# Kernel tuning notes

Measured on AMD Instinct MI355X. Metric: run time of the kernel, lower is better.

The kernel has to match this reference:

```python
"""One inference step (two layers) of a hybrid streaming encoder trunk.

Each layer: RMSNorm -> ONE combined input projection whose columns are split into
  [pooling channels (4 groups x 128) | short-conv B, C, v (3 x 512) | branch gates (2 x D)]
  branch A: multi-scale causal pooling mixer (trailing means over 2/4/8/16 positions minus
            the token, per-group linear map to D/4 each -> D wide, per-channel scale)
  branch B: short gated convolution y_b = W_b(B * dwconv3_causal(C * v)) -> D wide
  merge:    sigmoid(gate_a) * y_a + sigmoid(gate_b) * y_b, then ONE output projection, residual add
  then RMSNorm -> gated ConvFFN: up-projection (2F), causal depthwise width-3 conv,
            silu(gate) * value, down-projection, residual add.
One final RMSNorm.

Inputs:
  x_prompt  (BATCH, SEQ, D_MODEL)          first SEQ frames of new streams (positions 0..SEQ-1)
  x_sample  (DEC_BATCH, DEC_SEQ, D_MODEL)  next frames of running streams (positions PAST_LEN..)
  state_pool (DEPTH, DEC_BATCH, POOL_HIST, POOL_WIDTH)  last 15 pooling-input rows
  state_conv (DEPTH, DEC_BATCH, CONV_K-1, CONV_WIDTH)   last 2 rows of C*v (short-conv input)
  state_ffn  (DEPTH, DEC_BATCH, CONV_K-1, 2*D_FF)       last 2 up-projected FFN rows
  followed by the weights (leading DEPTH axis per layer).

Output tuple:
  (y_prompt   (BATCH, SEQ, D_MODEL),
   y_sample   (DEC_BATCH, DEC_SEQ, D_MODEL),
   pool_prompt (DEPTH, BATCH, POOL_HIST, POOL_WIDTH),
   conv_prompt (DEPTH, BATCH, CONV_K-1, CONV_WIDTH),
   ffn_prompt  (DEPTH, BATCH, CONV_K-1, 2*D_FF),
   pool_sample (DEPTH, DEC_BATCH, POOL_HIST, POOL_WIDTH),
   conv_sample (DEPTH, DEC_BATCH, CONV_K-1, CONV_WIDTH),
   ffn_sample  (DEPTH, DEC_BATCH, CONV_K-1, 2*D_FF))
"""
import jax, jax.numpy as jnp
from jax import lax

D_MODEL = 1024
BATCH = 8
SEQ = 4096
DEPTH = 2
DEC_BATCH = 16
DEC_SEQ = 64
PAST_LEN = 1024

POOL_WINDOWS = (2, 4, 8, 16)
POOL_GROUPS = 4
POOL_GROUP_DIM = 128
POOL_WIDTH = POOL_GROUPS * POOL_GROUP_DIM
POOL_OUT_GROUP = D_MODEL // POOL_GROUPS
POOL_HIST = max(POOL_WINDOWS) - 1
CONV_WIDTH = D_MODEL // 2
CONV_K = 3
N_BRANCH = 2
IN_WIDTH = POOL_WIDTH + 3 * CONV_WIDTH + N_BRANCH * D_MODEL
D_FF = 2816
EPS = 1e-6


def rmsnorm(x, g):
    xf = x.astype(jnp.float32)
    y = xf * lax.rsqrt(jnp.mean(xf * xf, axis=-1, keepdims=True) + EPS)
    return (y * g.astype(jnp.float32)).astype(x.dtype)


def causal_dwconv(u, buf, w):
    """u (B,S,C), buf (B,K-1,C) previous rows, w (K,C). Returns y (B,S,C), new buf."""
    S = u.shape[1]
    ext = jnp.concatenate([buf.astype(u.dtype), u], axis=1)
    y = sum(ext[:, k:k + S] * w[k] for k in range(CONV_K))
    return y, ext[:, -(CONV_K - 1):]


def pool_mixer(u, buf, pos, w_map, scale):
    """Multi-scale trailing-mean pooling minus identity.
    u (B,S,POOL_WIDTH), buf (B,POOL_HIST,POOL_WIDTH), pos (S,) absolute positions."""
    B, S, _ = u.shape
    ext = jnp.concatenate([buf.astype(u.dtype), u], axis=1)
    cs = jnp.cumsum(ext.astype(jnp.float32), axis=1)
    cs = jnp.pad(cs, ((0, 0), (1, 0), (0, 0)))
    outs = []
    for gi, win in enumerate(POOL_WINDOWS):
        sl = slice(gi * POOL_GROUP_DIM, (gi + 1) * POOL_GROUP_DIM)
        hi = cs[:, POOL_HIST + 1:POOL_HIST + 1 + S, sl]
        lo = cs[:, POOL_HIST + 1 - win:POOL_HIST + 1 - win + S, sl]
        cnt = jnp.minimum(win, pos + 1).astype(jnp.float32)[None, :, None]
        outs.append((hi - lo) / cnt)
    pooled = jnp.stack(outs, axis=2)
    mixed = (pooled - u.reshape(B, S, POOL_GROUPS, POOL_GROUP_DIM).astype(jnp.float32)).astype(u.dtype)
    y = jnp.einsum('bsgc,gcd->bsgd', mixed, w_map).reshape(B, S, D_MODEL)
    return y * scale, ext[:, -POOL_HIST:]


def layer(x, pool_buf, conv_buf, ffn_buf, pos, norm_mix_g, w_in, b_gate, w_pool_map,
          pool_scale, conv_w, w_conv_out, w_o, norm_ffn_g, w_up, ffn_conv_w, ffn_conv_b, w_down):
    h = rmsnorm(x, norm_mix_g)
    proj = jnp.einsum('bsd,de->bse', h, w_in)
    o = 0
    u_pool = proj[..., o:o + POOL_WIDTH]; o += POOL_WIDTH
    gb = proj[..., o:o + CONV_WIDTH]; o += CONV_WIDTH
    gc = proj[..., o:o + CONV_WIDTH]; o += CONV_WIDTH
    v = proj[..., o:o + CONV_WIDTH]; o += CONV_WIDTH
    gate_logits = proj[..., o:o + N_BRANCH * D_MODEL] + b_gate
    y_a, new_pool = pool_mixer(u_pool, pool_buf, pos, w_pool_map, pool_scale)
    cv, new_conv = causal_dwconv(gc * v, conv_buf, conv_w)
    y_b = jnp.einsum('bsc,cd->bsd', gb * cv, w_conv_out)
    gates = jax.nn.sigmoid(gate_logits.astype(jnp.float32)).astype(x.dtype)
    merged = gates[..., :D_MODEL] * y_a + gates[..., D_MODEL:] * y_b
    x = x + jnp.einsum('bsd,de->bse', merged, w_o)
    h = rmsnorm(x, norm_ffn_g)
    up = jnp.einsum('bsd,df->bsf', h, w_up)
    upc, new_ffn = causal_dwconv(up, ffn_buf, ffn_conv_w)
    upc = upc + ffn_conv_b
    act = jax.nn.silu(upc[..., D_FF:]) * upc[..., :D_FF]
    x = x + jnp.einsum('bsf,fd->bsd', act, w_down)
    return x, new_pool, new_conv, new_ffn


def setup_inputs(seed: int = 0) -> dict:
    key = jax.random.key(seed)
    ks = jax.random.split(key, 24)
    f32 = jnp.float32
    nrm = lambda k, shape, s: (jax.random.normal(k, shape, f32) * s)
    return {
        "x_prompt": nrm(ks[0], (BATCH, SEQ, D_MODEL), 1.0),
        "x_sample": nrm(ks[1], (DEC_BATCH, DEC_SEQ, D_MODEL), 1.0),
        "state_pool": nrm(ks[2], (DEPTH, DEC_BATCH, POOL_HIST, POOL_WIDTH), 1.0),
        "state_conv": nrm(ks[3], (DEPTH, DEC_BATCH, CONV_K - 1, CONV_WIDTH), 1.0),
        "state_ffn": nrm(ks[4], (DEPTH, DEC_BATCH, CONV_K - 1, 2 * D_FF), 1.0),
        "norm_mix_g": 1.0 + nrm(ks[5], (DEPTH, D_MODEL), 0.05),
        "w_in": nrm(ks[6], (DEPTH, D_MODEL, IN_WIDTH), D_MODEL ** -0.5),
        "b_gate": nrm(ks[7], (DEPTH, N_BRANCH * D_MODEL), 0.05),
        "w_pool_map": nrm(ks[8], (DEPTH, POOL_GROUPS, POOL_GROUP_DIM, POOL_OUT_GROUP), POOL_GROUP_DIM ** -0.5),
        "pool_scale": 1.0 + nrm(ks[9], (DEPTH, D_MODEL), 0.05),
        "conv_w": nrm(ks[10], (DEPTH, CONV_K, CONV_WIDTH), CONV_K ** -0.5),
        "w_conv_out": nrm(ks[11], (DEPTH, CONV_WIDTH, D_MODEL), CONV_WIDTH ** -0.5),
        "w_o": nrm(ks[12], (DEPTH, D_MODEL, D_MODEL), D_MODEL ** -0.5),
        "norm_ffn_g": 1.0 + nrm(ks[13], (DEPTH, D_MODEL), 0.05),
        "w_up": nrm(ks[14], (DEPTH, D_MODEL, 2 * D_FF), D_MODEL ** -0.5),
        "ffn_conv_w": nrm(ks[15], (DEPTH, CONV_K, 2 * D_FF), CONV_K ** -0.5),
        "ffn_conv_b": nrm(ks[16], (DEPTH, 2 * D_FF), 0.02),
        "w_down": nrm(ks[17], (DEPTH, D_FF, D_MODEL), D_FF ** -0.5),
        "final_norm_g": 1.0 + nrm(ks[18], (D_MODEL,), 0.05),
    }


def reference(x_prompt, x_sample, state_pool, state_conv, state_ffn, norm_mix_g, w_in, b_gate,
              w_pool_map, pool_scale, conv_w, w_conv_out, w_o, norm_ffn_g, w_up, ffn_conv_w,
              ffn_conv_b, w_down, final_norm_g):
    S_p = x_prompt.shape[1]
    S_s = x_sample.shape[1]
    pos_p = jnp.arange(S_p, dtype=jnp.int32)
    pos_s = PAST_LEN + jnp.arange(S_s, dtype=jnp.int32)
    zp_pool = jnp.zeros((x_prompt.shape[0], POOL_HIST, POOL_WIDTH), x_prompt.dtype)
    zp_conv = jnp.zeros((x_prompt.shape[0], CONV_K - 1, CONV_WIDTH), x_prompt.dtype)
    zp_ffn = jnp.zeros((x_prompt.shape[0], CONV_K - 1, 2 * D_FF), x_prompt.dtype)

    xp, xs = x_prompt, x_sample
    pp, cp, fp, ps, cs_, fs = [], [], [], [], [], []
    for l in range(DEPTH):
        params = (norm_mix_g[l], w_in[l], b_gate[l], w_pool_map[l], pool_scale[l], conv_w[l],
                  w_conv_out[l], w_o[l], norm_ffn_g[l], w_up[l], ffn_conv_w[l], ffn_conv_b[l], w_down[l])
        xp, a, b, c = layer(xp, zp_pool, zp_conv, zp_ffn, pos_p, *params)
        pp.append(a); cp.append(b); fp.append(c)
        xs, a, b, c = layer(xs, state_pool[l], state_conv[l], state_ffn[l], pos_s, *params)
        ps.append(a); cs_.append(b); fs.append(c)

    y_prompt = rmsnorm(xp, final_norm_g)
    y_sample = rmsnorm(xs, final_norm_g)
    return (y_prompt, y_sample, jnp.stack(pp), jnp.stack(cp), jnp.stack(fp),
            jnp.stack(ps), jnp.stack(cs_), jnp.stack(fs))
```

## Files before the change

kernel.hip:

```cpp
#include <hip/hip_runtime.h>
#include <hip/hip_cooperative_groups.h>
#include <cstdio>
#include <cstdint>
namespace cg = cooperative_groups;

namespace pg8 {
#define PG8_LAS __attribute__((address_space(3)))
typedef unsigned short bf16_t;
typedef short bf16x8 __attribute__((ext_vector_type(8)));
typedef float f32x4 __attribute__((ext_vector_type(4)));
typedef unsigned u32x4 __attribute__((ext_vector_type(4)));
constexpr int BM = 256, BK = 64, HALF = 128, HTB = HALF * BK * 2, STAGE_BYTES = 8 * HTB, NXCD = 8, WGM = 8;

__host__ __device__ __forceinline__ int lds_byte(int r, int c) { const int st = (r >> 4) * 2 + (c >> 5), rr = r & 15, cc = c & 31, ob = rr * 64 + cc * 2; return st * 1024 + (ob ^ (((ob >> 9) & 1) << 5)); }
__host__ __device__ __forceinline__ void stage_rc(int b, int& R, int& C) { const int st = b / 1024, sb = b % 1024, swz = sb ^ (((sb >> 9) & 1) << 5); R = (st >> 1) * 16 + swz / 64; C = (st & 1) * 32 + (swz % 64) / 2; }
__host__ __device__ __forceinline__ int perm32(int rho) { const int n = rho >> 4, i = rho & 15; return 8 * (i >> 2) + 4 * n + (i & 3); }

struct Unit { int pm, pn; };
struct Gemm { const bf16_t* A; const bf16_t* Bt; int M, N, K, lda, apn_shift, apn_bytes; };

struct StaticOrder {
    int nM, nN, nwg, G, c;
    __host__ __device__ void init(int M, int N, int G_, int c_) { nM = M / BM; nN = N / BM; nwg = nM * nN; G = G_; c = c_; }
    __host__ __device__ bool next(int i, Unit& u) const {
// ... 125 lines not shown
#undef PG8_WAIT_V
#undef PG8_WAIT_L
#undef PG8_BAR
#undef PG8_SCHED
}
}

typedef unsigned short bf16;
typedef float f32x4 __attribute__((ext_vector_type(4)));
typedef unsigned u32x4 __attribute__((ext_vector_type(4)));
typedef unsigned u32x2 __attribute__((ext_vector_type(2)));
#define LAS __attribute__((address_space(3)))

constexpr int D = 1024, MP = 32768, MS = 1024, M = MP + MS, NTILE = M / 256, NTP = MP / 256;
constexpr int INW = 4096, PW = 512, CW = 512, FF = 2816, FF2 = 5632;
constexpr float EPS = 1e-6f;
constexpr int NWAVES = 8, NTHR = 512;
constexpr int LDS_BYTES = 147456;
#ifndef PHMASK
#define PHMASK 0xFFFF
#endif
#ifndef PROBE
#define PROBE 0
#endif

constexpr size_t O_POOLP = (size_t)M * D;
constexpr size_t O_CONVP = O_POOLP + 2 * 8 * 15 * 512;
constexpr size_t O_FFNP = O_CONVP + 2 * 8 * 2 * 512;
constexpr size_t O_POOLS = O_FFNP + 2 * 8 * 2 * 5632;
constexpr size_t O_CONVS = O_POOLS + 2 * 16 * 15 * 512;
constexpr size_t O_FFNS = O_CONVS + 2 * 16 * 2 * 512;
constexpr size_t O_END = O_FFNS + 2 * 16 * 2 * 5632;

constexpr size_t MiB = 1u << 20;
constexpr size_t WS_SSQ = 1 * MiB;
constexpr size_t WS_W = 4 * MiB, W_LAYER = 28 * MiB;
constexpr size_t WO_IN = 0, WO_UP = 8 * MiB, WO_DN = 19 * MiB, WO_O = 24 * MiB + MiB / 2, WO_CO = 26 * MiB + MiB / 2, WO_MAP = 27 * MiB + MiB / 2;
constexpr size_t WS_XB = 60 * MiB;
constexpr size_t WS_ACTV = 126 * MiB;
constexpr size_t WS_UPOOL = WS_ACTV, WS_CVIN = WS_ACTV + 33 * MiB, WS_GB = WS_ACTV + 66 * MiB, WS_SA = WS_ACTV + 99 * MiB, WS_SB = WS_ACTV + 165 * MiB,
                 WS_MIXED = WS_ACTV + 231 * MiB, WS_GBCV = WS_ACTV + 264 * MiB, WS_MA = WS_ACTV;
constexpr size_t WS_ACT = WS_ACTV;
constexpr size_t WS_HALO = WS_ACTV + 182 * MiB;
constexpr size_t WS_END = WS_ACTV + 297 * MiB;
constexpr int BST_OFF = 131072 + 8192;
constexpr int EX_OFF = 131072;

__device__ __forceinline__ float bf_lo(unsigned w) { return __builtin_bit_cast(float, w << 16); }
__device__ __forceinline__ float bf_hi(unsigned w) { return __builtin_bit_cast(float, w & 0xffff0000u); }
__device__ __forceinline__ unsigned pk2(float lo, float hi) { return pg8::cvt_pk_bf16(lo, hi); }
__device__ __forceinline__ float sigmoidf_(float x) { return __builtin_amdgcn_rcpf(1.f + __builtin_amdgcn_exp2f(-1.44269504f * x)); }
#define UNPACK8(V_, F_) do { F_[0] = bf_lo((V_)[0]); F_[1] = bf_hi((V_)[0]); F_[2] = bf_lo((V_)[1]); F_[3] = bf_hi((V_)[1]); F_[4] = bf_lo((V_)[2]); F_[5] = bf_hi((V_)[2]); F_[6] = bf_lo((V_)[3]); F_[7] = bf_hi((V_)[3]); } while (0)

__device__ __forceinline__ void unit_rstd(const float* ssq, int pm, int wr, int fr, int fq, float (&r)[2][4]) {
    const int lane = fq * 16 + fr;
#pragma unroll
    for (int ai = 0; ai < 2; ++ai) {
        const f32x4* p = (const f32x4*)(ssq + (size_t)(pm * 256 + ai * 128 + wr * 64 + lane) * 16);
        const f32x4 a = p[0], b = p[1], c = p[2], d = p[3];
        const float s = ((a.x + a.y) + (a.z + a.w)) + ((b.x + b.y) + (b.z + b.w)) + ((c.x + c.y) + (c.z + c.w)) + ((d.x + d.y) + (d.z + d.w));
        const float rs = 1.0f / sqrtf(s * (1.0f / D) + EPS);
#pragma unroll
        for (int m = 0; m < 4; ++m) r[ai][m] = __shfl(rs, m * 16 + fr);
    }
}

template <class T> __device__ __forceinline__ T* launder_s(T* p) { asm volatile("" : "+s"(p)); return p; }
struct EpiProj {
    static constexpr bool PERM = true, AFTER_DRAIN = false;
    unsigned char* ws; float* out; const float* b_gate; const float* pool_scale; int l;
    __device__ __forceinline__ void operator()(const f32x4 (&acc)[2][2][4][2], const pg8::Unit& u, int wr, int wc, int fr, int fq) const {
        unsigned char* w_ = launder_s(ws); float* o_ = launder_s(out);
        float r[2][4]; unit_rstd((const float*)(w_ + WS_SSQ), u.pm, wr, fr, fq, r);
        const int pm = u.pm, pn = u.pn;
        const int lc0 = wc * 32 + 8 * fq;
        const bool samp = pm >= NTP;
        if (pn < 4) {
            bf16* O = (bf16*)(w_ + ((pn < 2) ? WS_UPOOL : WS_GB)); const int cb = (pn & 1) * 256 + lc0;
#pragma unroll
            for (int ai = 0; ai < 2; ++ai)
#pragma unroll
                for (int m = 0; m < 4; ++m) { const size_t row = (size_t)pm * 256 + ai * 128 + wr * 64 + m * 16 + fr; const float rr = r[ai][m];
#pragma unroll
                    for (int bj = 0; bj < 2; ++bj) { const f32x4 v0 = acc[ai][bj][m][0] * rr, v1 = acc[ai][bj][m][1] * rr; u32x4 w;
                        w.x = pk2(v0[0], v0[1]); w.y = pk2(v0[2], v0[3]); w.z = pk2(v1[0], v1[1]); w.w = pk2(v1[2], v1[3]);
                        *(u32x4*)(O + row * 512 + cb + bj * 128) = w; } }
            if (pn < 2 && (samp || ((pm & 15) == 15 && wr == 1)) && fr >= 1) {
                float* pool_p = o_ + O_POOLP + (size_t)l * 8 * 15 * 512; float* pool_s = o_ + O_POOLS + (size_t)l * 16 * 15 * 512;
#pragma unroll
                for (int ai = 0; ai < 2; ++ai) { if (!samp && ai == 0) continue;
                    float* sp = samp ? pool_s + ((size_t)((pm - NTP) * 4 + ai * 2 + wr) * 15 + (fr - 1)) * 512 : pool_p + ((size_t)(pm >> 4) * 15 + (fr - 1)) * 512;
                    const float rr = r[ai][3];
#pragma unroll
                    for (int bj = 0; bj < 2; ++bj) { *(f32x4*)(sp + cb + bj * 128) = acc[ai][bj][3][0] * rr; *(f32x4*)(sp + cb + bj * 128 + 4) = acc[ai][bj][3][1] * rr; } }
            }
        } else if (pn < 8) {
            const int cb = (pn - 4) * 128 + lc0; bf16* CVIN = (bf16*)(w_ + WS_CVIN);
            float* conv_p = o_ + O_CONVP + (size_t)l * 8 * 2 * 512; float* conv_s = o_ + O_CONVS + (size_t)l * 16 * 2 * 512;
#pragma unroll
            for (int ai = 0; ai < 2; ++ai)
#pragma unroll
                for (int m = 0; m < 4; ++m) { const size_t row = (size_t)pm * 256 + ai * 128 + wr * 64 + m * 16 + fr; const float rr = r[ai][m] * r[ai][m];
                    const f32x4 v0 = acc[ai][0][m][0] * acc[ai][1][m][0] * rr, v1 = acc[ai][0][m][1] * acc[ai][1][m][1] * rr; u32x4 w;
                    w.x = pk2(v0[0], v0[1]); w.y = pk2(v0[2], v0[3]); w.z = pk2(v1[0], v1[1]); w.w = pk2(v1[2], v1[3]);
                    *(u32x4*)(CVIN + row * 512 + cb) = w;
                    if (m == 3 && fr >= 14 && (samp || ((pm & 15) == 15 && wr == 1 && ai == 1))) {
                        float* sp = samp ? conv_s + ((size_t)((pm - NTP) * 4 + ai * 2 + wr) * 2 + (fr - 14)) * 512 : conv_p + ((size_t)(pm >> 4) * 2 + (fr - 14)) * 512;
                        *(f32x4*)(sp + cb) = v0; *(f32x4*)(sp + cb + 4) = v1; } }
        } else {
            const bool ga = pn < 12; bf16* O = (bf16*)(w_ + (ga ? WS_SA : WS_SB)); const int cb = ((pn - 8) & 3) * 256 + lc0; const float* bg = b_gate + (ga ? 0 : D);
#pragma unroll
            for (int bj = 0; bj < 2; ++bj) { const int c = cb + bj * 128;
                const f32x4 b0 = *(const f32x4*)(bg + c), b1 = *(const f32x4*)(bg + c + 4);
                f32x4 s0 = (f32x4){1.f, 1.f, 1.f, 1.f}, s1 = s0; if (ga) { s0 = *(const f32x4*)(pool_scale + c); s1 = *(const f32x4*)(pool_scale + c + 4); }
#pragma unroll
                for (int ai = 0; ai < 2; ++ai)
#pragma unroll
                    for (int m = 0; m < 4; ++m) { const size_t row = (size_t)pm * 256 + ai * 128 + wr * 64 + m * 16 + fr; const float rr = r[ai][m];
                        const f32x4 x0 = acc[ai][bj][m][0] * rr + b0, x1 = acc[ai][bj][m][1] * rr + b1; f32x4 v0, v1;
#pragma unroll
                        for (int e = 0; e < 4; ++e) { v0[e] = sigmoidf_(x0[e]) * s0[e]; v1[e] = sigmoidf_(x1[e]) * s1[e]; }
                        u32x4 w; w.x = pk2(v0[0], v0[1]); w.y = pk2(v0[2], v0[3]); w.z = pk2(v1[0], v1[1]); w.w = pk2(v1[2], v1[3]);
                        *(u32x4*)(O + row * 1024 + c) = w; } }
        }
    }
};

struct EpiMA {
    static constexpr bool PERM = true, AFTER_DRAIN = false;
    const bf16* SA; bf16* MA;
    __device__ __forceinline__ void operator()(const f32x4 (&acc)[2][2][4][2], const pg8::Unit& u, int wr, int wc, int fr, int fq) const {
        const int cb = u.pn * 256 + wc * 32 + 8 * fq;
#pragma unroll
        for (int ai = 0; ai < 2; ++ai)
#pragma unroll
            for (int m = 0; m < 4; ++m) { const size_t row = (size_t)u.pm * 256 + ai * 128 + wr * 64 + m * 16 + fr;
#pragma unroll
                for (int bj = 0; bj < 2; ++bj) { const size_t o = row * 1024 + cb + bj * 128; const u32x4 s = *(const u32x4*)(SA + o); float f[8]; UNPACK8(s, f);
                    const f32x4 a0 = acc[ai][bj][m][0], a1 = acc[ai][bj][m][1]; u32x4 w;
                    w.x = pk2(a0[0] * f[0], a0[1] * f[1]); w.y = pk2(a0[2] * f[2], a0[3] * f[3]); w.z = pk2(a1[0] * f[4], a1[1] * f[5]); w.w = pk2(a1[2] * f[6], a1[3] * f[7]);
                    *(u32x4*)(MA + o) = w; }
                asm volatile("" ::: "memory"); }
    }
};
struct EpiMerge {
    static constexpr bool PERM = true, AFTER_DRAIN = false;
    const bf16* SB; bf16* MA;
    __device__ __forceinline__ void operator()(const f32x4 (&acc)[2][2][4][2], const pg8::Unit& u, int wr, int wc, int fr, int fq) const {
        const int cb = u.pn * 256 + wc * 32 + 8 * fq;
#pragma unroll
        for (int ai = 0; ai < 2; ++ai)
#pragma unroll
            for (int m = 0; m < 4; ++m) { const size_t row = (size_t)u.pm * 256 + ai * 128 + wr * 64 + m * 16 + fr;
#pragma unroll
                for (int bj = 0; bj < 2; ++bj) { const size_t o = row * 1024 + cb + bj * 128; const u32x4 s = *(const u32x4*)(SB + o); const u32x4 p = *(const u32x4*)(MA + o);
                    float f[8], q[8]; UNPACK8(s, f); UNPACK8(p, q);
                    const f32x4 a0 = acc[ai][bj][m][0], a1 = acc[ai][bj][m][1]; u32x4 w;
                    w.x = pk2(a0[0] * f[0] + q[0], a0[1] * f[1] + q[1]); w.y = pk2(a0[2] * f[2] + q[2], a0[3] * f[3] + q[3]);
                    w.z = pk2(a1[0] * f[4] + q[4], a1[1] * f[5] + q[5]); w.w = pk2(a1[2] * f[6] + q[6], a1[3] * f[7] + q[7]);
                    *(u32x4*)(MA + o) = w; }
                asm volatile("" ::: "memory"); }
    }
};
struct EpiRes {
    static constexpr bool PERM = true, AFTER_DRAIN = false;
    const float* base_p; const float* base_s; float* out; bf16* xb; float* ssq;
    __device__ __forceinline__ void operator()(const f32x4 (&acc)[2][2][4][2], const pg8::Unit& u, int wr, int wc, int fr, int fq) const {
        const int pm = u.pm, cb = u.pn * 256 + wc * 32 + 8 * fq;
        const float* base = pm < NTP ? base_p + (size_t)pm * 256 * D : base_s + (size_t)(pm - NTP) * 256 * D;
#pragma unroll
        for (int ai = 0; ai < 2; ++ai)
#pragma unroll
            for (int m = 0; m < 4; ++m) { const int lr = ai * 128 + wr * 64 + m * 16 + fr; const size_t row = (size_t)pm * 256 + lr; float s = 0.f;
#pragma unroll
                for (int bj = 0; bj < 2; ++bj) { const int c = cb + bj * 128;
                    const f32x4 v0 = acc[ai][bj][m][0] + *(const f32x4*)(base + (size_t)lr * D + c), v1 = acc[ai][bj][m][1] + *(const f32x4*)(base + (size_t)lr * D + c + 4);
                    *(f32x4*)(out + row * D + c) = v0; *(f32x4*)(out + row * D + c + 4) = v1;
                    u32x4 w; w.x = pk2(v0[0], v0[1]); w.y = pk2(v0[2], v0[3]); w.z = pk2(v1[0], v1[1]); w.w = pk2(v1[2], v1[3]);
                    *(u32x4*)(xb + row * D + c) = w;
                    s += (v0[0] * v0[0] + v0[1] * v0[1]) + (v0[2] * v0[2] + v0[3] * v0[3]) + (v1[0] * v1[0] + v1[1] * v1[1]) + (v1[2] * v1[2] + v1[3] * v1[3]); }
                s += __shfl_xor(s, 16); s += __shfl_xor(s, 32);
                if (fq == 0) ssq[row * 16 + u.pn * 4 + wc] = s;
                asm volatile("" ::: "memory"); }
    }
};
template <int CTRL> __device__ __forceinline__ float dppf(float v) { return __builtin_bit_cast(float, __builtin_amdgcn_update_dpp(0, __builtin_bit_cast(int, v), CTRL, 0xf, 0xf, true)); }
#define DPP_SHR1 0x111
#define DPP_SHR2 0x112
#define DPP_SHL15 0x10F
#define DPP_SHL14 0x10E
struct EpiUpAct {
    static constexpr bool PERM = true, AFTER_DRAIN = false;
    unsigned char* ws; float* out; const float* fw; const float* fb; const float* sffn; LAS unsigned char* ex; int l;
    __device__ __forceinline__ void operator()(const f32x4 (&acc)[2][2][4][2], const pg8::Unit& u, int wr, int wc, int fr, int fq) const {
        unsigned char* w_ = launder_s(ws); float* o_ = launder_s(out);
        const int pm = u.pm, pn = u.pn; const bool samp = pm >= NTP;
        float r[2][4]; unit_rstd((const float*)(w_ + WS_SSQ), pm, wr, fr, fq, r);
        const int lc0 = wc * 32 + 8 * fq;
        f32x4 x[2][2][4][2];
#pragma unroll
        for (int ai = 0; ai < 2; ++ai)
#pragma unroll
            for (int bj = 0; bj < 2; ++bj)
#pragma unroll
                for (int m = 0; m < 4; ++m)
#pragma unroll
                    for (int n = 0; n < 2; ++n) x[ai][bj][m][n] = acc[ai][bj][m][n] * r[ai][m];
        {
            float* ffn_p = o_ + O_FFNP + (size_t)l * 8 * 2 * FF2; float* ffn_s = o_ + O_FFNS + (size_t)l * 16 * 2 * FF2; float* HALO = (float*)(w_ + WS_HALO) + (size_t)pm * 4 * FF2;
            if (fr >= 14) {
#pragma unroll
                for (int ai = 0; ai < 2; ++ai) {
                    if (samp || ((pm & 15) == 15 && wr == 1 && ai == 1)) {
                        float* sp = samp ? ffn_s + ((size_t)((pm - NTP) * 4 + ai * 2 + wr) * 2 + (fr - 14)) * FF2 : ffn_p + ((size_t)(pm >> 4) * 2 + (fr - 14)) * FF2;
#pragma unroll
                        for (int bj = 0; bj < 2; ++bj) { const int oc = bj * FF + pn * 128 + lc0; *(f32x4*)(sp + oc) = x[ai][bj][3][0]; *(f32x4*)(sp + oc + 4) = x[ai][bj][3][1]; } }
                }
                if (wr == 1) {
#pragma unroll
                    for (int bj = 0; bj < 2; ++bj) { float* hp = HALO + (size_t)(2 + fr - 14) * FF2 + pn * 256 + bj * 128 + lc0; *(f32x4*)hp = x[1][bj][3][0]; *(f32x4*)(hp + 4) = x[1][bj][3][1]; } }
            }
            if (fr < 2 && wr == 0) {
#pragma unroll
                for (int bj = 0; bj < 2; ++bj) { float* hp = HALO + (size_t)fr * FF2 + pn * 256 + bj * 128 + lc0; *(f32x4*)hp = x[0][bj][0][0]; *(f32x4*)(hp + 4) = x[0][bj][0][1]; } }
        }
        if (!samp) {
            if (fr >= 14) {
#pragma unroll
                for (int ai = 0; ai < 2; ++ai)
#pragma unroll
                    for (int bj = 0; bj < 2; ++bj)
#pragma unroll
                        for (int n = 0; n < 2; ++n) *(LAS f32x4*)(ex + ((((2 * ai + wr) * 2 + (fr - 14)) * 256) + bj * 128 + lc0 + 4 * n) * 4) = x[ai][bj][3][n];
            }
            asm volatile("s_waitcnt lgkmcnt(0)" ::: "memory"); __builtin_amdgcn_s_barrier(); asm volatile("" ::: "memory");
        }
        bf16* ACT = (bf16*)(w_ + WS_ACT);
        unsigned pk[2][4][2];
#pragma unroll
        for (int n = 0; n < 2; ++n) {
            const int f = pn * 128 + lc0 + 4 * n;
            const f32x4 wv0 = *(const f32x4*)(fw + f), wv1 = *(const f32x4*)(fw + FF2 + f), wv2 = *(const f32x4*)(fw + 2 * FF2 + f), bv = *(const f32x4*)(fb + f);
            const f32x4 wg0 = *(const f32x4*)(fw + FF + f), wg1 = *(const f32x4*)(fw + FF2 + FF + f), wg2 = *(const f32x4*)(fw + 2 * FF2 + FF + f), bg = *(const f32x4*)(fb + FF + f);
#pragma unroll
            for (int ai = 0; ai < 2; ++ai) {
                const int B = 2 * ai + wr;
                f32x4 e1v = (f32x4){0.f, 0.f, 0.f, 0.f}, e2v = e1v, e1g = e1v, e2g = e1v;
                if (fr < 2) {
// ... 58 lines not shown
__device__ __forceinline__ unsigned xb_ld(unsigned* p)              { return __hip_atomic_load(p, __ATOMIC_RELAXED, __HIP_MEMORY_SCOPE_AGENT); }
__device__ __forceinline__ unsigned xb_add(unsigned* p, unsigned v) { return __hip_atomic_fetch_add(p, v, __ATOMIC_RELAXED, __HIP_MEMORY_SCOPE_AGENT); }
__device__ __forceinline__ unsigned xb_xcc_id() { return (unsigned)__builtin_amdgcn_s_getreg((3 << 11) | 20) & 0xFu; }
#define XB_SPIN(cond, bar) do { unsigned _sp = 0; while (cond) { __builtin_amdgcn_s_sleep(1); \
    if ((++_sp & 255u) == 0u) { if (xb_ld(&(bar)[XB_TMO])) break; if (_sp > XB_SPIN_CAP) { atomicAdd(&(bar)[XB_TMO], 1u); break; } } } } while (0)
struct XcdBarrier { unsigned* bar; unsigned x; volatile LAS unsigned* st; };
__device__ __forceinline__ XcdBarrier xcd_barrier_post(unsigned* bar, volatile LAS unsigned* st) {
    XcdBarrier b; b.bar = bar; b.x = xb_xcc_id(); b.st = st;
    if (threadIdx.x == 0) (void)xb_add(&bar[XB_XCNT(b.x)], 1u);
    return b;
}
__device__ __forceinline__ void xcd_barrier_complete(unsigned* bar, unsigned x, unsigned& nloc, unsigned& nx) {
    const unsigned G = gridDim.x * gridDim.y * gridDim.z;
    unsigned sum, cnt, mine, sp = 0u;
    for (;;) {
        sum = 0u; cnt = 0u; mine = 0u;
#pragma unroll
        for (unsigned j = 0; j < 16; ++j) { const unsigned c = xb_ld(&bar[XB_XCNT(j)]); sum += c; cnt += (c > 0u) ? 1u : 0u; mine = (j == x) ? c : mine; }
        if (sum == G) break;
        __builtin_amdgcn_s_sleep(1);
        if ((++sp & 255u) == 0u) { if (xb_ld(&bar[XB_TMO])) break; if (sp > XB_SPIN_CAP) { atomicAdd(&bar[XB_TMO], 1u); break; } }
    }
    nloc = mine > 0u ? mine : 1u; nx = cnt > 0u ? cnt : 1u;
}
__device__ __forceinline__ void xcd_barrier(const XcdBarrier& b) {
    asm volatile("s_waitcnt vmcnt(0)" ::: "memory");
    __syncthreads();
    if (threadIdx.x == 0) {
        unsigned* bar = b.bar;
        __builtin_amdgcn_s_waitcnt(0);
        unsigned nloc = b.st[0], nx = b.st[1];
        if (nloc == 0u) { xcd_barrier_complete(bar, b.x, nloc, nx); b.st[0] = nloc; b.st[1] = nx; }
        const unsigned old = xb_add(&bar[XB_XSUB(b.x)], 1u);
        const unsigned gen = old / nloc;
        if (old + 1u == (gen + 1u) * nloc) {
            __builtin_amdgcn_fence(__ATOMIC_RELEASE, "agent");
            asm volatile("s_waitcnt vmcnt(0)" ::: "memory");
            const unsigned og = xb_add(&bar[XB_TOP], 1u);
            const unsigned tg = og / nx;
            if (og + 1u == (tg + 1u) * nx) xb_add(&bar[XB_TOPGEN], 1u);
            else XB_SPIN(xb_ld(&bar[XB_TOPGEN]) == tg, bar);
            __builtin_amdgcn_fence(__ATOMIC_ACQUIRE, "agent");
            xb_add(&bar[XB_XGEN(b.x)], 1u);
            asm volatile("s_waitcnt vmcnt(0)" ::: "memory");
        } else {
            XB_SPIN(xb_ld(&bar[XB_XGEN(b.x)]) == gen, bar);
            __builtin_amdgcn_fence(__ATOMIC_ACQUIRE, "agent");
            asm volatile("s_waitcnt vmcnt(0)" ::: "memory");
        }
    }
    __syncthreads();
}

struct Args { const float* in[19]; float* out; unsigned char* ws; };

struct Frame {
    LAS unsigned char* lds;
    int tid, lane, wave, G, bid;
};

__device__ __forceinline__ float wave_sum(float v) {
#pragma unroll
    for (int o = 1; o < 64; o <<= 1) v += __shfl_xor(v, o);
    return v;
}

__device__ __forceinline__ void tr_item(const float* W, int ldw, int srccol, int ks0, const float* gs, bf16* WT, int Kd, int dst_row, int kd0, bool zero, LAS float* scr, int lane) {
    if (!zero) {
#pragma unroll 8
        for (int i = 0; i < 32; ++i) { const int kk = 2 * i + (lane >> 5); float v = W[(size_t)(ks0 + kk) * ldw + srccol + (lane & 31)]; if (gs) v *= gs[ks0 + kk]; scr[kk * 33 + (lane & 31)] = v; }
    }
    asm volatile("s_waitcnt lgkmcnt(0)" ::: "memory");
    const int c = lane & 7;
#pragma unroll
    for (int j = 0; j < 4; ++j) { const int n = (lane >> 3) + 8 * j; const LAS float* s = scr + (8 * c) * 33 + n;
        u32x4 o;
        if (zero) { o = (u32x4){0u, 0u, 0u, 0u}; }
        else { o.x = pk2(s[0 * 33], s[1 * 33]); o.y = pk2(s[2 * 33], s[3 * 33]); o.z = pk2(s[4 * 33], s[5 * 33]); o.w = pk2(s[6 * 33], s[7 * 33]); }
        *(u32x4*)(WT + (size_t)(dst_row + n) * Kd + kd0 + 8 * c) = o; }
    asm volatile("s_waitcnt lgkmcnt(0)" ::: "memory");
}

constexpr int I_IN = 16 * 128, I_UP = 16 * 176, I_DN = 44 * 32, I_O = 16 * 32, I_CO = 8 * 32, I_MAP = 128;
constexpr int ITEMS_L = I_IN + I_UP + I_DN + I_O + I_CO + I_MAP;

__device__ __forceinline__ void p0_prologue(const Frame& F, const Args& a) {
    int tid_ = threadIdx.x; asm volatile("" : "+v"(tid_)); const int TID = tid_, LANE = tid_ & 63, WAVE = __builtin_amdgcn_readfirstlane(tid_ >> 6);
    LAS float* scr = (LAS float*)(F.lds + WAVE * 16384);
    const int gw = F.bid * NWAVES + WAVE, NGW = F.G * NWAVES;
    unsigned char* ws = a.ws;
    for (int it = gw; it < 2 * ITEMS_L; it += NGW) {
        const int l = it / ITEMS_L; int r = it % ITEMS_L;
        unsigned char* wl = ws + WS_W + (size_t)l * W_LAYER;
        if (r < I_IN) { const int kb = r / 128, n0 = (r % 128) * 32;
            const int src = (n0 < 1024 || n0 >= 2048) ? n0 : 1024 + 512 * (((n0 - 1024) % 256) / 128) + 128 * ((n0 - 1024) / 256) + (n0 % 128);
            tr_item(a.in[6] + (size_t)l * D * INW, INW, src, kb * 64, a.in[5] + l * D, (bf16*)(wl + WO_IN), D, n0, kb * 64, false, scr, LANE); continue; } r -= I_IN;
        if (r < I_UP) { const int kb = r / 176, n0 = (r % 176) * 32;
            const int src = ((n0 % 256) / 128) * FF + 128 * (n0 / 256) + (n0 % 128);
            tr_item(a.in[14] + (size_t)l * D * FF2, FF2, src, kb * 64, a.in[13] + l * D, (bf16*)(wl + WO_UP), D, n0, kb * 64, false, scr, LANE); continue; } r -= I_UP;
        if (r < I_DN) { const int kb = r / 32, n0 = (r % 32) * 32;
            tr_item(a.in[17] + (size_t)l * FF * D, D, n0, kb * 64, nullptr, (bf16*)(wl + WO_DN), FF, n0, kb * 64, false, scr, LANE); continue; } r -= I_DN;
        if (r < I_O) { const int kb = r / 32, n0 = (r % 32) * 32;
            tr_item(a.in[12] + (size_t)l * D * D, D, n0, kb * 64, nullptr, (bf16*)(wl + WO_O), D, n0, kb * 64, false, scr, LANE); continue; } r -= I_O;
        if (r < I_CO) { const int kb = r / 32, n0 = (r % 32) * 32;
            tr_item(a.in[11] + (size_t)l * CW * D, D, n0, kb * 64, nullptr, (bf16*)(wl + WO_CO), CW, n0, kb * 64, false, scr, LANE); continue; } r -= I_CO;
        { const int g = r / 32, kb = (r % 32) / 8, nb = r % 8; const bool zero = (kb >> 1) != (g & 1);
            tr_item(a.in[8] + (size_t)l * 4 * 128 * 256 + (size_t)g * 128 * 256, 256, nb * 32, (kb & 1) * 64, nullptr, (bf16*)(wl + WO_MAP), 256, g * 256 + nb * 32, kb * 64, zero, scr, LANE); }
// ... 82 lines not shown
                    else {
#pragma unroll
                        for (int e = 0; e < 8; ++e) x1[e] = 0.f; }
                    if (t >= 2) { const u32x4 w = *(const u32x4*)(CVIN + (size_t)(row - 2) * 512 + ch0); UNPACK8(w, x2); }
                    else if (samp) { const float* p = sconv + ((size_t)sq * 2 + t) * 512 + ch0; const f32x4 p0 = *(const f32x4*)p, p1 = *(const f32x4*)(p + 4);
#pragma unroll
                        for (int e = 0; e < 4; ++e) { x2[e] = p0[e]; x2[4 + e] = p1[e]; } }
                    else {
#pragma unroll
                        for (int e = 0; e < 8; ++e) x2[e] = 0.f; }
                }
                float o[8];
#pragma unroll
                for (int e = 0; e < 8; ++e) { o[e] = gb[e] * (w0[e] * x2[e] + w1[e] * x1[e] + w2[e] * x0[e]); x2[e] = x1[e]; x1[e] = x0[e]; }
                u32x4 w; w.x = pk2(o[0], o[1]); w.y = pk2(o[2], o[3]); w.z = pk2(o[4], o[5]); w.w = pk2(o[6], o[7]);
                *(u32x4*)(GBCV + (size_t)row * 512 + ch0) = w;
            }
        }
    }
}

__device__ __forceinline__ void ffn_fixup(const Frame& F, const Args& a, int l) {
    int tid_ = threadIdx.x; asm volatile("" : "+v"(tid_)); const int TID = tid_;
    unsigned char* ws = a.ws;
    const float* HALO = (const float*)(ws + WS_HALO); bf16* ACT = (bf16*)(ws + WS_ACT);
    const float* fw = a.in[15] + (size_t)l * 3 * FF2; const float* fb = a.in[16] + (size_t)l * FF2;
    const int total = NTP * 2 * 352, stride = F.G * NTHR;
    for (int idx = F.bid * NTHR + TID; idx < total; idx += stride) {
        const int pm = idx / 704, rem = idx % 704, rr = rem / 352, c8 = rem % 352;
        if ((pm & 15) == 0) continue;
        const int f0 = c8 * 8, pn = f0 >> 7, j0 = f0 & 127;
        float res[2][8];
#pragma unroll
        for (int h = 0; h < 2; ++h) {
            const int pc = pn * 256 + h * 128 + j0, oc = h * FF + f0;
            const float* p0 = HALO + ((size_t)pm * 4 + rr) * FF2 + pc;
            const float* p1 = rr == 1 ? HALO + ((size_t)pm * 4 + 0) * FF2 + pc : HALO + ((size_t)(pm - 1) * 4 + 3) * FF2 + pc;
            const float* p2 = rr == 1 ? HALO + ((size_t)(pm - 1) * 4 + 3) * FF2 + pc : HALO + ((size_t)(pm - 1) * 4 + 2) * FF2 + pc;
#pragma unroll
            for (int q = 0; q < 2; ++q) { const f32x4 x0 = *(const f32x4*)(p0 + 4 * q), x1 = *(const f32x4*)(p1 + 4 * q), x2 = *(const f32x4*)(p2 + 4 * q);
                const f32x4 w0 = *(const f32x4*)(fw + oc + 4 * q), w1 = *(const f32x4*)(fw + FF2 + oc + 4 * q), w2 = *(const f32x4*)(fw + 2 * FF2 + oc + 4 * q), b = *(const f32x4*)(fb + oc + 4 * q);
#pragma unroll
                for (int e = 0; e < 4; ++e) res[h][4 * q + e] = w0[e] * x2[e] + w1[e] * x1[e] + w2[e] * x0[e] + b[e]; }
        }
        float o[8];
#pragma unroll
        for (int e = 0; e < 8; ++e) o[e] = res[1][e] * sigmoidf_(res[1][e]) * res[0][e];
        u32x4 w; w.x = pk2(o[0], o[1]); w.y = pk2(o[2], o[3]); w.z = pk2(o[4], o[5]); w.w = pk2(o[6], o[7]);
        *(u32x4*)(ACT + ((size_t)pm * 256 + rr) * FF + f0) = w;
    }
}

__device__ __forceinline__ void final_norm(const Frame& F, const Args& a) {
    int tid_ = threadIdx.x; asm volatile("" : "+v"(tid_)); const int TID = tid_, LANE = tid_ & 63, WAVE = __builtin_amdgcn_readfirstlane(tid_ >> 6);
    const float* SSQ = (const float*)(a.ws + WS_SSQ); const float* g = a.in[18];
    const int gw = F.bid * NWAVES + WAVE, NGW = F.G * NWAVES;
    f32x4 gv[4];
#pragma unroll
    for (int j = 0; j < 4; ++j) gv[j] = ((const f32x4*)g)[LANE + 64 * j];
    for (int m = gw; m < M; m += NGW) {
        float s = LANE < 16 ? SSQ[(size_t)m * 16 + LANE] : 0.f;
        s = wave_sum(s);
        const float rs = 1.0f / sqrtf(s * (1.0f / D) + EPS);
        f32x4* xr = (f32x4*)(a.out + (size_t)m * D) + LANE;
#pragma unroll
        for (int j = 0; j < 4; ++j) { f32x4 v = xr[64 * j]; v = v * rs * gv[j]; xr[64 * j] = v; }
    }
}

typedef const __attribute__((address_space(4))) Args* KArgs;
__device__ __forceinline__ Args load_args(KArgs kp) {
    asm volatile("" : "+s"(kp)); Args a;
#pragma unroll
    for (int i = 0; i < 19; ++i) a.in[i] = kp->in[i];
    a.out = kp->out; a.ws = kp->ws; return a;
}

__global__ void __launch_bounds__(NTHR, 2) fwd_mega(Args a_unused) {
    extern __shared__ __attribute__((aligned(16))) unsigned char lds_raw[];
    cg::grid_group grid = cg::this_grid();
    KArgs kp = (KArgs)__builtin_amdgcn_kernarg_segment_ptr();
    Frame F;
    F.lds = (LAS unsigned char*)lds_raw;
    F.tid = threadIdx.x; F.lane = F.tid & 63; F.wave = __builtin_amdgcn_readfirstlane(F.tid >> 6);
    F.G = gridDim.x; F.bid = blockIdx.x;
    unsigned* barw;
    { const Args a = load_args(kp); barw = (unsigned*)a.ws; }
    if (blockIdx.x == 0) for (int i = threadIdx.x; i < XCD_BAR_WORDS; i += NTHR) __hip_atomic_store(barw + i, 0u, __ATOMIC_RELAXED, __HIP_MEMORY_SCOPE_AGENT);
    volatile LAS unsigned* bst = (volatile LAS unsigned*)(F.lds + BST_OFF);
    if (threadIdx.x < 4) bst[threadIdx.x] = 0u;
    __syncthreads();

    if constexpr (PHMASK & 1) { const Args a = load_args(kp); p0_prologue(F, a); }
    if constexpr (PROBE == 2) { __syncthreads(); const Args a = load_args(kp); p0_prologue(F, a); }
    grid.sync();
    const XcdBarrier xb = xcd_barrier_post(barw, bst);

#pragma unroll 1
    for (int l = 0; l < 2; ++l) {
        if constexpr (PHMASK & 2) {
            const Args a = load_args(kp); unsigned char* ws = a.ws; unsigned char* wl = ws + WS_W + (size_t)l * W_LAYER;
            pg8::Gemm g{(const bf16*)(ws + WS_XB), (const bf16*)(wl + WO_IN), M, INW, D, D, 0, 0}; pg8::StaticOrder S; S.init(M, INW, F.G, F.bid);
            EpiProj E{ws, a.out, a.in[7] + (size_t)l * 2 * D, a.in[9] + (size_t)l * D, l};
            pg8::gemm_phase<EpiProj, pg8::StaticOrder, true, true>(F.lds, g, S, E);
            if constexpr (PROBE == 4) { __syncthreads(); pg8::gemm_phase<EpiProj, pg8::StaticOrder, true, true>(F.lds, g, S, E); }
        }
        xcd_barrier(xb);
_Pragma("unroll 1")
        for (int rep = 0; rep < (PROBE == 3 ? 2 : 1); ++rep) { const Args a = load_args(kp); mix_elt(F, a, l); }
        xcd_barrier(xb);
        if constexpr (PHMASK & 8) {
            const Args a = load_args(kp); unsigned char* ws = a.ws; unsigned char* wl = ws + WS_W + (size_t)l * W_LAYER;
            pg8::Gemm g{(const bf16*)(ws + WS_MIXED), (const bf16*)(wl + WO_MAP), M, D, 256, PW, 1, 512}; pg8::StaticOrder S; S.init(M, D, F.G, F.bid);
            EpiMA E{(const bf16*)(ws + WS_SA), (bf16*)(ws + WS_MA)};
            pg8::gemm_phase<EpiMA, pg8::StaticOrder, true, true>(F.lds, g, S, E);
        }
        if constexpr (PHMASK & 16) {
            const Args a = load_args(kp); unsigned char* ws = a.ws; unsigned char* wl = ws + WS_W + (size_t)l * W_LAYER;
            pg8::Gemm g{(const bf16*)(ws + WS_GBCV), (const bf16*)(wl + WO_CO), M, D, CW, CW, 0, 0}; pg8::StaticOrder S; S.init(M, D, F.G, F.bid);
            EpiMerge E{(const bf16*)(ws + WS_SB), (bf16*)(ws + WS_MA)};
            pg8::gemm_phase<EpiMerge, pg8::StaticOrder, true, true>(F.lds, g, S, E);
        }
        xcd_barrier(xb);
        if constexpr (PHMASK & 32) {
            const Args a = load_args(kp); unsigned char* ws = a.ws; unsigned char* wl = ws + WS_W + (size_t)l * W_LAYER;
            pg8::Gemm g{(const bf16*)(ws + WS_MA), (const bf16*)(wl + WO_O), M, D, D, D, 0, 0}; pg8::StaticOrder S; S.init(M, D, F.G, F.bid);
            EpiRes E{l == 0 ? a.in[0] : a.out, l == 0 ? a.in[1] : a.out + (size_t)MP * D, a.out, (bf16*)(ws + WS_XB), (float*)(ws + WS_SSQ)};
            pg8::gemm_phase<EpiRes, pg8::StaticOrder, true, true>(F.lds, g, S, E);
        }
        xcd_barrier(xb);
        if constexpr (PHMASK & 64) {
            const Args a = load_args(kp); unsigned char* ws = a.ws; unsigned char* wl = ws + WS_W + (size_t)l * W_LAYER;
            pg8::Gemm g{(const bf16*)(ws + WS_XB), (const bf16*)(wl + WO_UP), M, FF2, D, D, 0, 0}; pg8::StaticOrder S; S.init(M, FF2, F.G, F.bid);
            EpiUpAct E{ws, a.out, a.in[15] + (size_t)l * 3 * FF2, a.in[16] + (size_t)l * FF2, a.in[4] + (size_t)l * 16 * 2 * FF2, F.lds + EX_OFF, l};
            pg8::gemm_phase<EpiUpAct, pg8::StaticOrder, true, true>(F.lds, g, S, E);
            if constexpr (PROBE == 5) { __syncthreads(); pg8::gemm_phase<EpiUpAct, pg8::StaticOrder, true, true>(F.lds, g, S, E); }
        }
        xcd_barrier(xb);
        if constexpr (PHMASK & 128) { const Args a = load_args(kp); ffn_fixup(F, a, l); }
        xcd_barrier(xb);
        if constexpr (PHMASK & 256) {
            const Args a = load_args(kp); unsigned char* ws = a.ws; unsigned char* wl = ws + WS_W + (size_t)l * W_LAYER;
            pg8::Gemm g{(const bf16*)(ws + WS_ACT), (const bf16*)(wl + WO_DN), M, D, FF, FF, 0, 0}; pg8::StaticOrder S; S.init(M, D, F.G, F.bid);
            EpiRes E{a.out, a.out + (size_t)MP * D, a.out, (bf16*)(ws + WS_XB), (float*)(ws + WS_SSQ)};
            pg8::gemm_phase<EpiRes, pg8::StaticOrder, true, true>(F.lds, g, S, E);
        }
        xcd_barrier(xb);
    }
    if constexpr (PHMASK & 512) { const Args a = load_args(kp); final_norm(F, a); }
    if constexpr (PROBE == 1) { for (int i = 0; i < 16; ++i) xcd_barrier(xb); }
}

extern "C" void kernel_launch(void* const* d_in, const int* in_sizes, int n_in, void* d_out, int out_size, void* d_ws, size_t ws_size, hipStream_t stream) {
    static int grid = 0;
    if (grid == 0) {
        if (n_in != 19 || in_sizes[0] != MP * D || (size_t)out_size != O_END || ws_size < WS_END) {
            fprintf(stderr, "kernel_launch: unexpected shapes: n_in %d in0 %d out %d ws %zu (need %zu)\n", n_in, n_in > 0 ? in_sizes[0] : -1, out_size, ws_size, (size_t)WS_END); grid = -1; return; }
        int dev = 0, cus = 0, per_cu = 0;
        hipGetDevice(&dev); hipDeviceGetAttribute(&cus, hipDeviceAttributeMultiprocessorCount, dev);
        if (hipFuncSetAttribute((const void*)fwd_mega, hipFuncAttributeMaxDynamicSharedMemorySize, LDS_BYTES) != hipSuccess) { fprintf(stderr, "kernel_launch: hipFuncSetAttribute failed\n"); grid = -1; return; }
        if (hipOccupancyMaxActiveBlocksPerMultiprocessor(&per_cu, (const void*)fwd_mega, NTHR, LDS_BYTES) != hipSuccess || per_cu < 1) { fprintf(stderr, "kernel_launch: occupancy query says %d\n", per_cu); per_cu = 1; }
        (void)hipGetLastError();
        grid = cus;
    }
    if (grid < 0) return;
    Args a{};
    for (int i = 0; i < 19; ++i) a.in[i] = (const float*)d_in[i];
    a.out = (float*)d_out; a.ws = (unsigned char*)d_ws;
    void* args[] = {&a};
    hipError_t e = hipLaunchCooperativeKernel((const void*)fwd_mega, dim3(grid), dim3(NTHR), args, LDS_BYTES, stream);
    if (e != hipSuccess) fprintf(stderr, "cooperative launch failed: %s (grid %d)\n", hipGetErrorString(e), grid);
}
```

Measured before the change: 2.782 ms.

## Keep residual stream in bf16 workspace and reload kernel args to cut register pressure

The residual epilogues no longer read and write an fp32 residual in the output buffer. They read the previous bf16 residual from the workspace, add the GEMM result, store bf16, and compute the sum of squares from the rounded values. The final norm reads this bf16 residual and writes fp32 output. Epilogue structs and barrier state now reload pointers from kernel-argument memory instead of holding them in registers, to lower SGPR/VGPR pressure. The residual now accumulates in bf16 across layers, which loses precision. The layer-0 residual also appears to come from the workspace copy rather than the fp32 input, which relies on the prologue having written it.

```diff
diff --git a/kernel.hip b/kernel.hip
--- a/kernel.hip
+++ b/kernel.hip
@@ -201,6 +201,15 @@
 __device__ __forceinline__ float sigmoidf_(float x) { return __builtin_amdgcn_rcpf(1.f + __builtin_amdgcn_exp2f(-1.44269504f * x)); }
 #define UNPACK8(V_, F_) do { F_[0] = bf_lo((V_)[0]); F_[1] = bf_hi((V_)[0]); F_[2] = bf_lo((V_)[1]); F_[3] = bf_hi((V_)[1]); F_[4] = bf_lo((V_)[2]); F_[5] = bf_hi((V_)[2]); F_[6] = bf_lo((V_)[3]); F_[7] = bf_hi((V_)[3]); } while (0)
 
+struct Args { const float* in[19]; float* out; unsigned char* ws; };
+typedef const __attribute__((address_space(4))) Args* KArgs;
+__device__ __forceinline__ Args load_args(KArgs kp) {
+    asm volatile("" : "+s"(kp)); Args a;
+#pragma unroll
+    for (int i = 0; i < 19; ++i) a.in[i] = kp->in[i];
+    a.out = kp->out; a.ws = kp->ws; return a;
+}
+
 __device__ __forceinline__ void unit_rstd(const float* ssq, int pm, int wr, int fr, int fq, float (&r)[2][4]) {
     const int lane = fq * 16 + fr;
 #pragma unroll
@@ -217,9 +226,9 @@
 template <class T> __device__ __forceinline__ T* launder_s(T* p) { asm volatile("" : "+s"(p)); return p; }
 struct EpiProj {
     static constexpr bool PERM = true, AFTER_DRAIN = false;
-    unsigned char* ws; float* out; const float* b_gate; const float* pool_scale; int l;
+    KArgs kp; int l;
     __device__ __forceinline__ void operator()(const f32x4 (&acc)[2][2][4][2], const pg8::Unit& u, int wr, int wc, int fr, int fq) const {
-        unsigned char* w_ = launder_s(ws); float* o_ = launder_s(out);
+        const Args a_ = load_args(kp); unsigned char* w_ = a_.ws; float* o_ = a_.out; const float* b_gate = a_.in[7] + (size_t)l * 2 * D; const float* pool_scale = a_.in[9] + (size_t)l * D;
         float r[2][4]; unit_rstd((const float*)(w_ + WS_SSQ), u.pm, wr, fr, fq, r);
         const int pm = u.pm, pn = u.pn;
         const int lc0 = wc * 32 + 8 * fq;
@@ -313,24 +322,31 @@
 };
 struct EpiRes {
     static constexpr bool PERM = true, AFTER_DRAIN = false;
-    const float* base_p; const float* base_s; float* out; bf16* xb; float* ssq;
+    bf16* xb; float* ssq;
     __device__ __forceinline__ void operator()(const f32x4 (&acc)[2][2][4][2], const pg8::Unit& u, int wr, int wc, int fr, int fq) const {
         const int pm = u.pm, cb = u.pn * 256 + wc * 32 + 8 * fq;
-        const float* base = pm < NTP ? base_p + (size_t)pm * 256 * D : base_s + (size_t)(pm - NTP) * 256 * D;
 #pragma unroll
         for (int ai = 0; ai < 2; ++ai)
 #pragma unroll
-            for (int m = 0; m < 4; ++m) { const int lr = ai * 128 + wr * 64 + m * 16 + fr; const size_t row = (size_t)pm * 256 + lr; float s = 0.f;
-#pragma unroll
-                for (int bj = 0; bj < 2; ++bj) { const int c = cb + bj * 128;
-                    const f32x4 v0 = acc[ai][bj][m][0] + *(const f32x4*)(base + (size_t)lr * D + c), v1 = acc[ai][bj][m][1] + *(const f32x4*)(base + (size_t)lr * D + c + 4);
-                    *(f32x4*)(out + row * D + c) = v0; *(f32x4*)(out + row * D + c + 4) = v1;
-                    u32x4 w; w.x = pk2(v0[0], v0[1]); w.y = pk2(v0[2], v0[3]); w.z = pk2(v1[0], v1[1]); w.w = pk2(v1[2], v1[3]);
-                    *(u32x4*)(xb + row * D + c) = w;
-                    s += (v0[0] * v0[0] + v0[1] * v0[1]) + (v0[2] * v0[2] + v0[3] * v0[3]) + (v1[0] * v1[0] + v1[1] * v1[1]) + (v1[2] * v1[2] + v1[3] * v1[3]); }
+          for (int mh = 0; mh < 2; ++mh) {
+            u32x4 old[2][2];
+#pragma unroll
+            for (int mm = 0; mm < 2; ++mm)
+#pragma unroll
+                for (int bj = 0; bj < 2; ++bj) old[mm][bj] = *(const u32x4*)(xb + ((size_t)pm * 256 + ai * 128 + wr * 64 + (2 * mh + mm) * 16 + fr) * D + cb + bj * 128);
+#pragma unroll
+            for (int mm = 0; mm < 2; ++mm) { const int m = 2 * mh + mm; const size_t row = (size_t)pm * 256 + ai * 128 + wr * 64 + m * 16 + fr; float s = 0.f;
+#pragma unroll
+                for (int bj = 0; bj < 2; ++bj) { float f[8]; UNPACK8(old[mm][bj], f);
+                    const f32x4 a0 = acc[ai][bj][m][0], a1 = acc[ai][bj][m][1]; u32x4 w;
+                    w.x = pk2(a0[0] + f[0], a0[1] + f[1]); w.y = pk2(a0[2] + f[2], a0[3] + f[3]); w.z = pk2(a1[0] + f[4], a1[1] + f[5]); w.w = pk2(a1[2] + f[6], a1[3] + f[7]);
+                    *(u32x4*)(xb + row * D + cb + bj * 128) = w;
+                    float g[8]; UNPACK8(w, g);
+                    s += (g[0] * g[0] + g[1] * g[1]) + (g[2] * g[2] + g[3] * g[3]) + (g[4] * g[4] + g[5] * g[5]) + (g[6] * g[6] + g[7] * g[7]); }
                 s += __shfl_xor(s, 16); s += __shfl_xor(s, 32);
-                if (fq == 0) ssq[row * 16 + u.pn * 4 + wc] = s;
-                asm volatile("" ::: "memory"); }
+                if (fq == 0) ssq[row * 16 + u.pn * 4 + wc] = s; }
+            asm volatile("" ::: "memory");
+          }
     }
 };
 template <int CTRL> __device__ __forceinline__ float dppf(float v) { return __builtin_bit_cast(float, __builtin_amdgcn_update_dpp(0, __builtin_bit_cast(int, v), CTRL, 0xf, 0xf, true)); }
@@ -340,9 +356,10 @@
 #define DPP_SHL14 0x10E
 struct EpiUpAct {
     static constexpr bool PERM = true, AFTER_DRAIN = false;
-    unsigned char* ws; float* out; const float* fw; const float* fb; const float* sffn; LAS unsigned char* ex; int l;
+    KArgs kp; LAS unsigned char* ex; int l;
     __device__ __forceinline__ void operator()(const f32x4 (&acc)[2][2][4][2], const pg8::Unit& u, int wr, int wc, int fr, int fq) const {
-        unsigned char* w_ = launder_s(ws); float* o_ = launder_s(out);
+        const Args a_ = load_args(kp); unsigned char* w_ = a_.ws; float* o_ = a_.out;
+        const float* fw = a_.in[15] + (size_t)l * 3 * FF2; const float* fb = a_.in[16] + (size_t)l * FF2; const float* sffn = a_.in[4] + (size_t)l * 16 * 2 * FF2;
         const int pm = u.pm, pn = u.pn; const bool samp = pm >= NTP;
         float r[2][4]; unit_rstd((const float*)(w_ + WS_SSQ), pm, wr, fr, fq, r);
         const int lc0 = wc * 32 + 8 * fq;
@@ -507,7 +524,6 @@
     __syncthreads();
 }
 
-struct Args { const float* in[19]; float* out; unsigned char* ws; };
 
 struct Frame {
     LAS unsigned char* lds;
@@ -696,28 +712,24 @@
 }
 
 __device__ __forceinline__ void final_norm(const Frame& F, const Args& a) {
-    int tid_ = threadIdx.x; asm volatile("" : "+v"(tid_)); const int TID = tid_, LANE = tid_ & 63, WAVE = __builtin_amdgcn_readfirstlane(tid_ >> 6);
-    const float* SSQ = (const float*)(a.ws + WS_SSQ); const float* g = a.in[18];
+    int tid_ = threadIdx.x; asm volatile("" : "+v"(tid_)); const int LANE = tid_ & 63, WAVE = __builtin_amdgcn_readfirstlane(tid_ >> 6);
+    const float* SSQ = (const float*)(a.ws + WS_SSQ); const bf16* XB = (const bf16*)(a.ws + WS_XB); const float* g = a.in[18];
     const int gw = F.bid * NWAVES + WAVE, NGW = F.G * NWAVES;
-    f32x4 gv[4];
-#pragma unroll
-    for (int j = 0; j < 4; ++j) gv[j] = ((const f32x4*)g)[LANE + 64 * j];
+    f32x4 gv[2][2];
+#pragma unroll
+    for (int j = 0; j < 2; ++j) { gv[j][0] = *(const f32x4*)(g + 512 * j + 8 * LANE); gv[j][1] = *(const f32x4*)(g + 512 * j + 8 * LANE + 4); }
     for (int m = gw; m < M; m += NGW) {
         float s = LANE < 16 ? SSQ[(size_t)m * 16 + LANE] : 0.f;
         s = wave_sum(s);
         const float rs = 1.0f / sqrtf(s * (1.0f / D) + EPS);
-        f32x4* xr = (f32x4*)(a.out + (size_t)m * D) + LANE;
-#pragma unroll
-        for (int j = 0; j < 4; ++j) { f32x4 v = xr[64 * j]; v = v * rs * gv[j]; xr[64 * j] = v; }
-    }
-}
-
-typedef const __attribute__((address_space(4))) Args* KArgs;
-__device__ __forceinline__ Args load_args(KArgs kp) {
-    asm volatile("" : "+s"(kp)); Args a;
-#pragma unroll
-    for (int i = 0; i < 19; ++i) a.in[i] = kp->in[i];
-    a.out = kp->out; a.ws = kp->ws; return a;
+        float* orow = a.out + (size_t)m * D;
+#pragma unroll
+        for (int j = 0; j < 2; ++j) { const u32x4 w = *(const u32x4*)(XB + (size_t)m * D + 512 * j + 8 * LANE); float f[8]; UNPACK8(w, f);
+            f32x4 o0, o1;
+#pragma unroll
+            for (int e = 0; e < 4; ++e) { o0[e] = f[e] * rs * gv[j][0][e]; o1[e] = f[4 + e] * rs * gv[j][1][e]; }
+            *(f32x4*)(orow + 512 * j + 8 * LANE) = o0; *(f32x4*)(orow + 512 * j + 8 * LANE + 4) = o1; }
+    }
 }
 
 __global__ void __launch_bounds__(NTHR, 2) fwd_mega(Args a_unused) {
@@ -728,31 +740,31 @@
     F.lds = (LAS unsigned char*)lds_raw;
     F.tid = threadIdx.x; F.lane = F.tid & 63; F.wave = __builtin_amdgcn_readfirstlane(F.tid >> 6);
     F.G = gridDim.x; F.bid = blockIdx.x;
-    unsigned* barw;
-    { const Args a = load_args(kp); barw = (unsigned*)a.ws; }
-    if (blockIdx.x == 0) for (int i = threadIdx.x; i < XCD_BAR_WORDS; i += NTHR) __hip_atomic_store(barw + i, 0u, __ATOMIC_RELAXED, __HIP_MEMORY_SCOPE_AGENT);
-    volatile LAS unsigned* bst = (volatile LAS unsigned*)(F.lds + BST_OFF);
-    if (threadIdx.x < 4) bst[threadIdx.x] = 0u;
+    { const Args a = load_args(kp); unsigned* barw = (unsigned*)a.ws;
+      if (blockIdx.x == 0) for (int i = threadIdx.x; i < XCD_BAR_WORDS; i += NTHR) __hip_atomic_store(barw + i, 0u, __ATOMIC_RELAXED, __HIP_MEMORY_SCOPE_AGENT);
+      volatile LAS unsigned* bst = (volatile LAS unsigned*)(F.lds + BST_OFF);
+      if (threadIdx.x < 4) bst[threadIdx.x] = 0u; }
     __syncthreads();
 
     if constexpr (PHMASK & 1) { const Args a = load_args(kp); p0_prologue(F, a); }
     if constexpr (PROBE == 2) { __syncthreads(); const Args a = load_args(kp); p0_prologue(F, a); }
     grid.sync();
-    const XcdBarrier xb = xcd_barrier_post(barw, bst);
+    { const Args a = load_args(kp); (void)xcd_barrier_post((unsigned*)a.ws, (volatile LAS unsigned*)(F.lds + BST_OFF)); }
+#define GRID_BAR() do { const Args a_ = load_args(kp); XcdBarrier b_; b_.bar = (unsigned*)a_.ws; b_.x = xb_xcc_id(); b_.st = (volatile LAS unsigned*)(F.lds + BST_OFF); xcd_barrier(b_); } while (0)
 
 #pragma unroll 1
     for (int l = 0; l < 2; ++l) {
         if constexpr (PHMASK & 2) {
             const Args a = load_args(kp); unsigned char* ws = a.ws; unsigned char* wl = ws + WS_W + (size_t)l * W_LAYER;
             pg8::Gemm g{(const bf16*)(ws + WS_XB), (const bf16*)(wl + WO_IN), M, INW, D, D, 0, 0}; pg8::StaticOrder S; S.init(M, INW, F.G, F.bid);
-            EpiProj E{ws, a.out, a.in[7] + (size_t)l * 2 * D, a.in[9] + (size_t)l * D, l};
+            EpiProj E{kp, l};
             pg8::gemm_phase<EpiProj, pg8::StaticOrder, true, true>(F.lds, g, S, E);
             if constexpr (PROBE == 4) { __syncthreads(); pg8::gemm_phase<EpiProj, pg8::StaticOrder, true, true>(F.lds, g, S, E); }
         }
-        xcd_barrier(xb);
+        GRID_BAR();
 _Pragma("unroll 1")
         for (int rep = 0; rep < (PROBE == 3 ? 2 : 1); ++rep) { const Args a = load_args(kp); mix_elt(F, a, l); }
-        xcd_barrier(xb);
+        GRID_BAR();
         if constexpr (PHMASK & 8) {
             const Args a = load_args(kp); unsigned char* ws = a.ws; unsigned char* wl = ws + WS_W + (size_t)l * W_LAYER;
             pg8::Gemm g{(const bf16*)(ws + WS_MIXED), (const bf16*)(wl + WO_MAP), M, D, 256, PW, 1, 512}; pg8::StaticOrder S; S.init(M, D, F.G, F.bid);
@@ -765,34 +777,34 @@
             EpiMerge E{(const bf16*)(ws + WS_SB), (bf16*)(ws + WS_MA)};
             pg8::gemm_phase<EpiMerge, pg8::StaticOrder, true, true>(F.lds, g, S, E);
         }
-        xcd_barrier(xb);
+        GRID_BAR();
         if constexpr (PHMASK & 32) {
             const Args a = load_args(kp); unsigned char* ws = a.ws; unsigned char* wl = ws + WS_W + (size_t)l * W_LAYER;
             pg8::Gemm g{(const bf16*)(ws + WS_MA), (const bf16*)(wl + WO_O), M, D, D, D, 0, 0}; pg8::StaticOrder S; S.init(M, D, F.G, F.bid);
-            EpiRes E{l == 0 ? a.in[0] : a.out, l == 0 ? a.in[1] : a.out + (size_t)MP * D, a.out, (bf16*)(ws + WS_XB), (float*)(ws + WS_SSQ)};
+            EpiRes E{(bf16*)(ws + WS_XB), (float*)(ws + WS_SSQ)};
             pg8::gemm_phase<EpiRes, pg8::StaticOrder, true, true>(F.lds, g, S, E);
         }
-        xcd_barrier(xb);
+        GRID_BAR();
         if constexpr (PHMASK & 64) {
             const Args a = load_args(kp); unsigned char* ws = a.ws; unsigned char* wl = ws + WS_W + (size_t)l * W_LAYER;
             pg8::Gemm g{(const bf16*)(ws + WS_XB), (const bf16*)(wl + WO_UP), M, FF2, D, D, 0, 0}; pg8::StaticOrder S; S.init(M, FF2, F.G, F.bid);
-            EpiUpAct E{ws, a.out, a.in[15] + (size_t)l * 3 * FF2, a.in[16] + (size_t)l * FF2, a.in[4] + (size_t)l * 16 * 2 * FF2, F.lds + EX_OFF, l};
+            EpiUpAct E{kp, F.lds + EX_OFF, l};
             pg8::gemm_phase<EpiUpAct, pg8::StaticOrder, true, true>(F.lds, g, S, E);
             if constexpr (PROBE == 5) { __syncthreads(); pg8::gemm_phase<EpiUpAct, pg8::StaticOrder, true, true>(F.lds, g, S, E); }
         }
-        xcd_barrier(xb);
+        GRID_BAR();
         if constexpr (PHMASK & 128) { const Args a = load_args(kp); ffn_fixup(F, a, l); }
-        xcd_barrier(xb);
+        GRID_BAR();
         if constexpr (PHMASK & 256) {
             const Args a = load_args(kp); unsigned char* ws = a.ws; unsigned char* wl = ws + WS_W + (size_t)l * W_LAYER;
             pg8::Gemm g{(const bf16*)(ws + WS_ACT), (const bf16*)(wl + WO_DN), M, D, FF, FF, 0, 0}; pg8::StaticOrder S; S.init(M, D, F.G, F.bid);
-            EpiRes E{a.out, a.out + (size_t)MP * D, a.out, (bf16*)(ws + WS_XB), (float*)(ws + WS_SSQ)};
+            EpiRes E{(bf16*)(ws + WS_XB), (float*)(ws + WS_SSQ)};
             pg8::gemm_phase<EpiRes, pg8::StaticOrder, true, true>(F.lds, g, S, E);
         }
-        xcd_barrier(xb);
+        GRID_BAR();
     }
     if constexpr (PHMASK & 512) { const Args a = load_args(kp); final_norm(F, a); }
-    if constexpr (PROBE == 1) { for (int i = 0; i < 16; ++i) xcd_barrier(xb); }
+    if constexpr (PROBE == 1) { for (int i = 0; i < 16; ++i) GRID_BAR(); }
 }
 
 extern "C" void kernel_launch(void* const* d_in, const int* in_sizes, int n_in, void* d_out, int out_size, void* d_ws, size_t ws_size, hipStream_t stream) {
```

Measured after the change: 2.522 ms. 1.1x faster.
